# Optimization experiments

Hardware: AMD Instinct MI355X
Metric: run time of the kernel (lower is better)

Reference implementation:

```python
"""Hybrid bidirectional encoder block (Hymba-style parallel head groups), one layer, two request batches.

Inputs:
  x_prompt (BATCH, SEQ, D_MODEL), x_sample (DEC_BATCH, DEC_SEQ, D_MODEL)
  p_prompt (DEPTH, BATCH, SEQ, PLE_DIM), p_sample (DEPTH, DEC_BATCH, DEC_SEQ, PLE_DIM)
  shared per-layer weights stacked over DEPTH, plus a final RMSNorm gain.
Outputs: (y_prompt (BATCH, SEQ, D_MODEL), y_sample (DEC_BATCH, DEC_SEQ, D_MODEL)).

Per layer: RMSNorm -> one combined input projection whose columns are split between
(a) windowed GQA with per-head sink logit and ALiBi (|t-s| <= 128, banded 128-blocks) and
(b) bidirectional multi-head latent attention (low-rank q / kv, decoupled rotary key);
per-group output RMSNorm, concatenation, one output projection, residual add;
RMSNorm -> SwiGLU FFN -> residual add; sigmoid-gated per-layer input embedding added;
final RMSNorm.
"""
import jax, jax.numpy as jnp
from jax import lax
import numpy as np

D_MODEL = 1024
BATCH = 2
SEQ = 16384
DEPTH = 1
DEC_BATCH = 8
DEC_SEQ = 4096

PLE_DIM = 256
BLOCK = 128
WINDOW = 128
SWA_HEADS = 8
SWA_KV_HEADS = 2
SWA_GROUP = SWA_HEADS // SWA_KV_HEADS
SWA_HEAD_DIM = 64
MLA_HEADS = 8
MLA_NOPE_DIM = 64
MLA_ROPE_DIM = 32
MLA_V_DIM = 64
MLA_Q_RANK = 256
MLA_KV_RANK = 128
ROPE_THETA = 10000.0
D_FF = 2816
EPS = 1e-6
NEG_INF = -1e30

SWA_Q_W = SWA_HEADS * SWA_HEAD_DIM
SWA_KV_W = SWA_KV_HEADS * SWA_HEAD_DIM
SWA_OUT_W = SWA_HEADS * SWA_HEAD_DIM
MLA_OUT_W = MLA_HEADS * MLA_V_DIM
MIX_W = SWA_OUT_W + MLA_OUT_W
OFF_Q = 0
OFF_K = OFF_Q + SWA_Q_W
OFF_V = OFF_K + SWA_KV_W
OFF_CQ = OFF_V + SWA_KV_W
OFF_CKV = OFF_CQ + MLA_Q_RANK
OFF_KR = OFF_CKV + MLA_KV_RANK
IN_W = OFF_KR + MLA_ROPE_DIM


def rmsnorm(x, g):
    xf = x.astype(jnp.float32)
    r = lax.rsqrt(jnp.mean(xf * xf, axis=-1, keepdims=True) + EPS)
    return (xf * r).astype(x.dtype) * g


def alibi_slopes():
    s = 2.0 ** (-8.0 * np.arange(1, SWA_HEADS + 1, dtype=np.float32) / SWA_HEADS)
    return jnp.asarray(s, dtype=jnp.float32).reshape(SWA_KV_HEADS, SWA_GROUP)


def rope(x):
    S, D = x.shape[1], x.shape[-1]
    half = D // 2
    inv = ROPE_THETA ** (-jnp.arange(half, dtype=jnp.float32) / half)
    ang = jnp.arange(S, dtype=jnp.float32)[:, None] * inv[None, :]
    shape = (S,) + (1,) * (x.ndim - 3) + (half,)
    cos = jnp.cos(ang).reshape(shape).astype(x.dtype)
    sin = jnp.sin(ang).reshape(shape).astype(x.dtype)
    x1, x2 = x[..., :half], x[..., half:]
    return jnp.concatenate([x1 * cos - x2 * sin, x2 * cos + x1 * sin], axis=-1)


def swa_attention(q, k, v, sink):
    """Windowed GQA, |t-s| <= WINDOW, ALiBi bias, per-head sink logit.
    q (B,S,SWA_HEADS,Dh); k,v (B,S,SWA_KV_HEADS,Dh); sink (SWA_HEADS,). Returns (B,S,SWA_OUT_W)."""
    B, S = q.shape[0], q.shape[1]
    nb = S // BLOCK
    qb = q.reshape(B, nb, BLOCK, SWA_KV_HEADS, SWA_GROUP, SWA_HEAD_DIM)
    pad = ((0, 0), (BLOCK, BLOCK), (0, 0), (0, 0))
    kp = jnp.pad(k, pad).reshape(B, nb + 2, BLOCK, SWA_KV_HEADS, SWA_HEAD_DIM)
    vp = jnp.pad(v, pad).reshape(B, nb + 2, BLOCK, SWA_KV_HEADS, SWA_HEAD_DIM)
    kb = jnp.concatenate([kp[:, :-2], kp[:, 1:-1], kp[:, 2:]], axis=2)
    vb = jnp.concatenate([vp[:, :-2], vp[:, 1:-1], vp[:, 2:]], axis=2)
    s = jnp.einsum('bnqkgd,bnckd->bnkgqc', qb, kb).astype(jnp.float32) * (SWA_HEAD_DIM ** -0.5)
    a = jnp.arange(BLOCK)[:, None]
    c = jnp.arange(3 * BLOCK)[None, :]
    rel = c - BLOCK - a
    key_pos = jnp.arange(nb)[:, None] * BLOCK + jnp.arange(3 * BLOCK)[None, :] - BLOCK
    valid = (jnp.abs(rel) <= WINDOW)[None] & ((key_pos >= 0) & (key_pos < S))[:, None, :]
    dist = jnp.abs(rel).astype(jnp.float32)
    s = s - alibi_slopes()[:, :, None, None] * dist
    s = jnp.where(valid[None, :, None, None], s, NEG_INF)
    sink_b = sink.astype(jnp.float32).reshape(SWA_KV_HEADS, SWA_GROUP)[:, :, None, None]
    m = jnp.maximum(jnp.max(s, axis=-1, keepdims=True), sink_b)
    e = jnp.exp(s - m)
    den = jnp.sum(e, axis=-1, keepdims=True) + jnp.exp(sink_b - m)
    o = jnp.einsum('bnkgqc,bnckd->bnqkgd', (e / den).astype(v.dtype), vb)
    return o.reshape(B, S, SWA_OUT_W)


def mla_attention(q_nope, q_rope, k_nope, k_rope, v):
    """Bidirectional MLA, dense over all keys, swept in 128-query blocks.
    q_nope (B,S,H,64) q_rope (B,S,H,32) k_nope (B,S,H,64) k_rope (B,S,32) v (B,S,H,64)."""
    B, S = q_nope.shape[0], q_nope.shape[1]
    nb = S // BLOCK
    scale = (MLA_NOPE_DIM + MLA_ROPE_DIM) ** -0.5

    def to_blocks(t):
        return jnp.moveaxis(t.reshape((B, nb, BLOCK) + t.shape[2:]), 1, 0)

    def one_block(qs):
        qn, qr = qs
        s = jnp.einsum('bqhd,bshd->bhqs', qn, k_nope) + jnp.einsum('bqhd,bsd->bhqs', qr, k_rope)
        p = jax.nn.softmax(s.astype(jnp.float32) * scale, axis=-1)
        return jnp.einsum('bhqs,bshd->bqhd', p.astype(v.dtype), v)

    o = lax.map(one_block, (to_blocks(q_nope), to_blocks(q_rope)))
    return jnp.moveaxis(o, 0, 1).reshape(B, S, MLA_OUT_W)


def encoder_layer(h, p_i, g_mix, w_in, g_cq, w_uq, g_ckv, w_ukv, sink, g_swa_out, g_mla_out, w_o,
                  g_ffn, w_ffn_gate, w_ffn_up, w_ffn_down, g_ple, w_ple_gate, w_ple_proj):
    B, S = h.shape[0], h.shape[1]
    n = rmsnorm(h, g_mix)
    proj = n @ w_in
    q = proj[..., OFF_Q:OFF_K].reshape(B, S, SWA_HEADS, SWA_HEAD_DIM)
    k = proj[..., OFF_K:OFF_V].reshape(B, S, SWA_KV_HEADS, SWA_HEAD_DIM)
    v = proj[..., OFF_V:OFF_CQ].reshape(B, S, SWA_KV_HEADS, SWA_HEAD_DIM)
    o_swa = swa_attention(q, k, v, sink)
    c_q = rmsnorm(proj[..., OFF_CQ:OFF_CKV], g_cq)
    qm = (c_q @ w_uq).reshape(B, S, MLA_HEADS, MLA_NOPE_DIM + MLA_ROPE_DIM)
    q_nope, q_rope = qm[..., :MLA_NOPE_DIM], rope(qm[..., MLA_NOPE_DIM:])
    c_kv = rmsnorm(proj[..., OFF_CKV:OFF_KR], g_ckv)
    kv = (c_kv @ w_ukv).reshape(B, S, MLA_HEADS, MLA_NOPE_DIM + MLA_V_DIM)
    k_nope, v_m = kv[..., :MLA_NOPE_DIM], kv[..., MLA_NOPE_DIM:]
    k_rope = rope(proj[..., OFF_KR:IN_W])
    o_mla = mla_attention(q_nope, q_rope, k_nope, k_rope, v_m)
    mix = jnp.concatenate([rmsnorm(o_swa, g_swa_out), rmsnorm(o_mla, g_mla_out)], axis=-1) @ w_o
    h = h + mix
    n2 = rmsnorm(h, g_ffn)
    h = h + (jax.nn.silu(n2 @ w_ffn_gate) * (n2 @ w_ffn_up)) @ w_ffn_down
    gate = jax.nn.sigmoid(rmsnorm(h, g_ple) @ w_ple_gate)
    h = h + gate * (p_i @ w_ple_proj)
    return h


def encoder(x, p, g_mix, w_in, g_cq, w_uq, g_ckv, w_ukv, sink, g_swa_out, g_mla_out, w_o,
            g_ffn, w_ffn_gate, w_ffn_up, w_ffn_down, g_ple, w_ple_gate, w_ple_proj, g_final):
    h = x
    for i in range(DEPTH):
        h = encoder_layer(h, p[i], g_mix[i], w_in[i], g_cq[i], w_uq[i], g_ckv[i], w_ukv[i], sink[i],
                          g_swa_out[i], g_mla_out[i], w_o[i], g_ffn[i], w_ffn_gate[i], w_ffn_up[i],
                          w_ffn_down[i], g_ple[i], w_ple_gate[i], w_ple_proj[i])
    return rmsnorm(h, g_final)


def setup_inputs(seed: int = 0) -> dict:
    key = jax.random.key(seed)
    ks = jax.random.split(key, 24)
    f32 = jnp.float32

    def w(k, shape, fan_in):
        return jax.random.normal(k, shape, f32) * (fan_in ** -0.5)

    def g(k, shape):
        return 1.0 + 0.01 * jax.random.normal(k, shape, f32)

    L = DEPTH
    return {
        "x_prompt": jax.random.normal(ks[0], (BATCH, SEQ, D_MODEL), f32),
        "x_sample": jax.random.normal(ks[1], (DEC_BATCH, DEC_SEQ, D_MODEL), f32),
        "p_prompt": jax.random.normal(ks[2], (DEPTH, BATCH, SEQ, PLE_DIM), f32),
        "p_sample": jax.random.normal(ks[3], (DEPTH, DEC_BATCH, DEC_SEQ, PLE_DIM), f32),
        "g_mix": g(ks[4], (L, D_MODEL)),
        "w_in": w(ks[5], (L, D_MODEL, IN_W), D_MODEL),
        "g_cq": g(ks[6], (L, MLA_Q_RANK)),
        "w_uq": w(ks[7], (L, MLA_Q_RANK, MLA_HEADS * (MLA_NOPE_DIM + MLA_ROPE_DIM)), MLA_Q_RANK),
        "g_ckv": g(ks[8], (L, MLA_KV_RANK)),
        "w_ukv": w(ks[9], (L, MLA_KV_RANK, MLA_HEADS * (MLA_NOPE_DIM + MLA_V_DIM)), MLA_KV_RANK),
        "sink": 0.5 * jax.random.normal(ks[10], (L, SWA_HEADS), f32),
        "g_swa_out": g(ks[11], (L, SWA_OUT_W)),
        "g_mla_out": g(ks[12], (L, MLA_OUT_W)),
        "w_o": w(ks[13], (L, MIX_W, D_MODEL), MIX_W),
        "g_ffn": g(ks[14], (L, D_MODEL)),
        "w_ffn_gate": w(ks[15], (L, D_MODEL, D_FF), D_MODEL),
        "w_ffn_up": w(ks[16], (L, D_MODEL, D_FF), D_MODEL),
        "w_ffn_down": w(ks[17], (L, D_FF, D_MODEL), D_FF),
        "g_ple": g(ks[18], (L, D_MODEL)),
        "w_ple_gate": w(ks[19], (L, D_MODEL, D_MODEL), D_MODEL),
        "w_ple_proj": w(ks[20], (L, PLE_DIM, D_MODEL), PLE_DIM),
        "g_final": g(ks[21], (D_MODEL,)),
    }


def reference(x_prompt, x_sample, p_prompt, p_sample, g_mix, w_in, g_cq, w_uq, g_ckv, w_ukv, sink,
              g_swa_out, g_mla_out, w_o, g_ffn, w_ffn_gate, w_ffn_up, w_ffn_down, g_ple, w_ple_gate,
              w_ple_proj, g_final):
    y_prompt = encoder(x_prompt, p_prompt, g_mix, w_in, g_cq, w_uq, g_ckv, w_ukv, sink, g_swa_out,
                       g_mla_out, w_o, g_ffn, w_ffn_gate, w_ffn_up, w_ffn_down, g_ple, w_ple_gate,
                       w_ple_proj, g_final)
    y_sample = encoder(x_sample, p_sample, g_mix, w_in, g_cq, w_uq, g_ckv, w_ukv, sink, g_swa_out,
                       g_mla_out, w_o, g_ffn, w_ffn_gate, w_ffn_up, w_ffn_down, g_ple, w_ple_gate,
                       w_ple_proj, g_final)
    return (y_prompt, y_sample)
```

## Files before the change

### kernel.hip

```cpp
#include <hip/hip_runtime.h>
#include <hip/hip_cooperative_groups.h>
#include <cstdio>
#include <cstdint>
namespace cg = cooperative_groups;

#ifndef PREFIX_K
#define PREFIX_K 0
#endif
#ifndef MULTI_LAUNCH
#define MULTI_LAUNCH 0
#endif

typedef unsigned short bf16_t;
typedef short bf16x8 __attribute__((ext_vector_type(8)));
typedef float f32x2 __attribute__((ext_vector_type(2)));
typedef float f32x4 __attribute__((ext_vector_type(4)));
typedef float f32x16 __attribute__((ext_vector_type(16)));
typedef unsigned u32x2 __attribute__((ext_vector_type(2)));
typedef unsigned u32x4 __attribute__((ext_vector_type(4)));
typedef __bf16 hbf16x2 __attribute__((ext_vector_type(2)));

#define DI __device__ __forceinline__

constexpr int T = 65536, TP = 32768;
constexpr float EPS = 1e-6f;
constexpr float LOG2E = 1.4426950408889634f;
constexpr float QSCALE_SWA = 0.125f * LOG2E;
constexpr float QSCALE_MLA = 0.10206207261596577f * LOG2E;
constexpr int NPHASE = 10;
constexpr int NTHR = 512;
constexpr int LDS_BYTES = 131072;

struct KArgs { const float* in[22]; float* out; unsigned char* ws; int ph_lo, ph_hi; };

struct Params {
    const float *x_p, *x_s, *p_p, *p_s;
    const float *g_mix, *w_in, *g_cq, *w_uq, *g_ckv, *w_ukv, *sink, *g_swa, *g_mla, *w_o, *g_ffn, *w_gate, *w_up, *w_down, *g_ple, *w_pg, *w_pp, *g_final;
    float* out;
    bf16_t *wt_in, *wt_uq, *wt_ukv, *wt_o, *wt_gu, *wt_d, *wt_pg, *wt_pp;
    float *rx, *rs_cq, *rs_ckv, *rs_oswa, *rs_omla, *rs_h1, *rs_h2, *rs_h3;
    f32x2* rope;
    bf16_t *xb, *cq, *ckv, *qm;
    bf16_t *o, *qs, *ks, *vst, *kr, *km, *vmt, *hb, *act, *pb, *ppb;
};

DI Params make_params(const KArgs& a) {
    Params p;
    const float* const* in = a.in;
    p.x_p = in[0]; p.x_s = in[1]; p.p_p = in[2]; p.p_s = in[3];
    p.g_mix = in[4]; p.w_in = in[5]; p.g_cq = in[6]; p.w_uq = in[7]; p.g_ckv = in[8]; p.w_ukv = in[9]; p.sink = in[10];
    p.g_swa = in[11]; p.g_mla = in[12]; p.w_o = in[13]; p.g_ffn = in[14]; p.w_gate = in[15]; p.w_up = in[16]; p.w_down = in[17];
    p.g_ple = in[18]; p.w_pg = in[19]; p.w_pp = in[20]; p.g_final = in[21];
    p.out = a.out;
    unsigned char* ws = a.ws; unsigned char* ob = (unsigned char*)a.out;
    constexpr size_t MB = (size_t)1 << 20;
    size_t off = 0;
    p.wt_in = (bf16_t*)(ws + off); off += (size_t)1280 * 1024 * 2;
    p.wt_uq = (bf16_t*)(ws + off); off += (size_t)768 * 256 * 2;
    p.wt_ukv = (bf16_t*)(ws + off); off += (size_t)1024 * 128 * 2;
    p.wt_o = (bf16_t*)(ws + off); off += (size_t)1024 * 1024 * 2;
    p.wt_gu = (bf16_t*)(ws + off); off += (size_t)5632 * 1024 * 2;
    p.wt_d = (bf16_t*)(ws + off); off += (size_t)1024 * 2816 * 2;
    p.wt_pg = (bf16_t*)(ws + off); off += (size_t)1024 * 1024 * 2;
    p.wt_pp = (bf16_t*)(ws + off); off += (size_t)1024 * 256 * 2;
    float* misc = (float*)(ws + 25 * MB);
    p.rx = misc; p.rs_cq = misc + T; p.rs_ckv = misc + 2 * T; p.rs_oswa = misc + 3 * T; p.rs_omla = misc + 4 * T; p.rs_h1 = misc + 5 * T; p.rs_h2 = misc + 6 * T; p.rs_h3 = misc + 7 * T;
    p.rope = (f32x2*)(ws + 27 * MB);
    p.o = (bf16_t*)(ws + 32 * MB); p.qs = (bf16_t*)(ws + 160 * MB); p.ks = (bf16_t*)(ws + 224 * MB); p.vst = (bf16_t*)(ws + 240 * MB);
    p.kr = (bf16_t*)(ws + 256 * MB); p.km = (bf16_t*)(ws + 264 * MB); p.vmt = (bf16_t*)(ws + 328 * MB);
    p.hb = (bf16_t*)(ws + 384 * MB); p.act = (bf16_t*)(ws + 32 * MB); p.pb = (bf16_t*)(ws + 32 * MB); p.ppb = (bf16_t*)(ws + 64 * MB);
    p.xb = (bf16_t*)(ob); p.cq = (bf16_t*)(ob + 128 * MB); p.ckv = (bf16_t*)(ob + 160 * MB); p.qm = (bf16_t*)(ob);
    return p;
}

DI unsigned cvt_pk(float lo, float hi) {
    f32x2 v = {lo, hi};
    hbf16x2 b = __builtin_convertvector(v, hbf16x2);
    return __builtin_bit_cast(unsigned, b);
}
DI void st_bf16x4(bf16_t* p, f32x4 v) { u32x2 w; w.x = cvt_pk(v[0], v[1]); w.y = cvt_pk(v[2], v[3]); *(u32x2*)p = w; }
DI bf16_t f2bf(float x) { unsigned u = __float_as_uint(x); u += 0x7fffu + ((u >> 16) & 1u); return (bf16_t)(u >> 16); }
DI void glds16(const void* g, void* l) { __builtin_amdgcn_global_load_lds((const unsigned*)g, (__attribute__((address_space(3))) unsigned*)l, 16, 0, 0); }
DI float fexp2(float x) { return __builtin_amdgcn_exp2f(x); }
DI void atomic_addf(float* p, float v) { unsafeAtomicAdd(p, v); }

constexpr int HT = 128 * 64;
DI int lds_byte(int r, int c) { const int st = (r >> 4) * 2 + (c >> 5), rr = r & 15, cc = c & 31, ob = rr * 64 + cc * 2; return st * 1024 + (ob ^ (((ob >> 9) & 1) << 5)); }
DI void stage_rc(int b, int& R, int& C) { const int st = b / 1024, sb = b % 1024, swz = sb ^ (((sb >> 9) & 1) << 5); R = (st >> 1) * 16 + swz / 64; C = (st & 1) * 32 + (swz % 64) / 2; }

DI void gemm256(f32x4 (&acc)[2][2][4][2], const bf16_t* A, int lda, const bf16_t* Bt, int ldb, int nt, unsigned char* smem, int tid_in) {
    bf16_t* shm = (bf16_t*)smem;
    int tid = tid_in; asm volatile("" : "+v"(tid));
    const int wid = __builtin_amdgcn_readfirstlane(tid >> 6), lane = tid & 63, wr = wid >> 2, wc = wid & 3, fr = lane & 15, fq = lane >> 4;
    int R0, C0, R1, C1; stage_rc(tid * 16, R0, C0); stage_rc(tid * 16 + 8192, R1, C1);
    const unsigned oa0 = (unsigned)(R0 * lda + C0), oa1 = (unsigned)(R1 * lda + C1), ob0 = (unsigned)(R0 * ldb + C0), ob1 = (unsigned)(R1 * ldb + C1);
    const size_t ha = (size_t)128 * lda, hb = (size_t)128 * ldb;
#define SA(b, h) (shm + ((b) * 2 + (h)) * HT)
#define SB(b, h) (shm + (4 + (b) * 2 + (h)) * HT)
#define STAGE_A(P, h, kt) do { const bf16_t* g_ = A + (h) * ha + (size_t)(kt) * 64; glds16(g_ + oa0, (char*)(P) + tid * 16); glds16(g_ + oa1, (char*)(P) + tid * 16 + 8192); } while (0)
#define STAGE_B(P, h, kt) do { const bf16_t* g_ = Bt + (h) * hb + (size_t)(kt) * 64; glds16(g_ + ob0, (char*)(P) + tid * 16); glds16(g_ + ob1, (char*)(P) + tid * 16 + 8192); } while (0)
#define LDA(dst, b, h) for (int m = 0; m < 4; ++m) for (int k = 0; k < 2; ++k) dst[m][k] = *reinterpret_cast<const bf16x8*>((char*)SA(b, h) + lds_byte(wr * 64 + m * 16 + fr, k * 32 + fq * 8))
#define LDB(dst, b, h) for (int n = 0; n < 2; ++n) for (int k = 0; k < 2; ++k) dst[n][k] = *reinterpret_cast<const bf16x8*>((char*)SB(b, h) + lds_byte(wc * 32 + n * 16 + fr, k * 32 + fq * 8))
#define MMA(ai, bj, At_, Bt_) do { __builtin_amdgcn_s_setprio(1); \
    for (int m = 0; m < 4; ++m) for (int n = 0; n < 2; ++n) for (int k = 0; k < 2; ++k) \
        acc[ai][bj][m][n] = __builtin_amdgcn_mfma_f32_16x16x32_bf16(Bt_[n][k], At_[m][k], acc[ai][bj][m][n], 0, 0, 0); \
    __builtin_amdgcn_s_setprio(0); } while (0)
#define WAIT_V(n) asm volatile("s_waitcnt vmcnt(" #n ")" ::: "memory")
#define WAIT_L(n) asm volatile("s_waitcnt lgkmcnt(" #n ")" ::: "memory")
#define BAR __builtin_amdgcn_s_barrier()
#define SCHED __builtin_amdgcn_sched_barrier(0)
    bf16x8 At[4][2], B0[2][2], B1[2][2];
    STAGE_B(SB(0, 0), 0, 0); STAGE_A(SA(0, 0), 0, 0);
    STAGE_B(SB(0, 1), 1, 0); STAGE_A(SA(0, 1), 1, 0);
    if (wr == 1) BAR;
    WAIT_V(4); BAR;
    STAGE_B(SB(1, 0), 0, 1); STAGE_A(SA(1, 0), 0, 1); STAGE_B(SB(1, 1), 1, 1);
    WAIT_V(6); BAR;
#pragma unroll 1
    for (int t = 0; t < nt - 2; t += 2) {
        LDB(B0, 0, 0); SCHED; LDA(At, 0, 0); STAGE_A(SA(1, 1), 1, t + 1);
        WAIT_L(8); BAR; WAIT_L(0); MMA(0, 0, At, B0); BAR; SCHED;
        LDB(B1, 0, 1); STAGE_B(SB(0, 0), 0, t + 2);
        BAR; WAIT_L(0); MMA(0, 1, At, B1); BAR;
        LDA(At, 0, 1); STAGE_A(SA(0, 0), 0, t + 2);
        BAR; WAIT_L(0); MMA(1, 0, At, B0); BAR; SCHED;
        STAGE_B(SB(0, 1), 1, t + 2);
        WAIT_V(6); BAR; MMA(1, 1, At, B1); BAR;
        LDB(B0, 1, 0); SCHED; LDA(At, 1, 0); STAGE_A(SA(0, 1), 1, t + 2);
        WAIT_L(8); BAR; WAIT_L(0); MMA(0, 0, At, B0); BAR; SCHED;
        LDB(B1, 1, 1); STAGE_B(SB(1, 0), 0, t + 3);
        BAR; WAIT_L(0); MMA(0, 1, At, B1); BAR;
        LDA(At, 1, 1); STAGE_A(SA(1, 0), 0, t + 3);
        BAR; WAIT_L(0); MMA(1, 0, At, B0); BAR; SCHED;
        STAGE_B(SB(1, 1), 1, t + 3);
        WAIT_V(6); BAR; MMA(1, 1, At, B1); BAR;
    }
    { LDB(B0, 0, 0); LDA(At, 0, 0); STAGE_A(SA(1, 1), 1, nt - 1);
      BAR; WAIT_L(0); MMA(0, 0, At, B0); BAR;
      LDB(B1, 0, 1); BAR; WAIT_L(0); MMA(0, 1, At, B1); BAR;
      LDA(At, 0, 1); WAIT_V(4); BAR; WAIT_L(0); MMA(1, 0, At, B0); MMA(1, 1, At, B1); BAR; }
    { LDB(B0, 1, 0); LDA(At, 1, 0); WAIT_V(2); BAR; WAIT_L(0); MMA(0, 0, At, B0); BAR;
      LDB(B1, 1, 1); WAIT_V(0); BAR; WAIT_L(0); MMA(0, 1, At, B1); BAR;
      LDA(At, 1, 1); BAR; WAIT_L(0); MMA(1, 0, At, B0); MMA(1, 1, At, B1); BAR; }
    if (wr == 0) BAR;
#undef SA
#undef SB
#undef STAGE_A
#undef STAGE_B
#undef LDA
#undef LDB
#undef MMA
#undef WAIT_V
#undef WAIT_L
#undef BAR
#undef SCHED
}

DI void tile_decode(int L, int nN, int& pm, int& pn) {
    const int q = (256 * nN) >> 3, xcd = L & 7, off = L >> 3;
    const int wgid = xcd * q + off, nig = 8 * nN, gid = wgid / nig, rem = wgid % nig;
// ... 183 lines not shown
#pragma unroll
                    for (int bj = 0; bj < 2; ++bj) {
                        const int head = pn * 2 + bj;
                        if (wc < 2) {
#pragma unroll
                            for (int n = 0; n < 2; ++n) st_bf16x4(p.km + (size_t)row * 512 + head * 64 + wc * 32 + n * 16 + 4 * fq, acc[ai][bj][m][n] * r);
                        } else {
                            bf16_t* vb = p.vmt + (size_t)(row - s) * 512 + (size_t)head * 64 * S + s;
#pragma unroll
                            for (int n = 0; n < 2; ++n)
#pragma unroll
                                for (int j = 0; j < 4; ++j) vb[(size_t)((wc - 2) * 32 + n * 16 + 4 * fq + j) * S] = f2bf(acc[ai][bj][m][n][j] * r);
                        }
                    }
                } }
        }
    }
}

DI bf16x8 pack8(const f32x16& x, int s8) {
    u32x4 w;
    w.x = cvt_pk(x[s8 + 0], x[s8 + 1]); w.y = cvt_pk(x[s8 + 2], x[s8 + 3]); w.z = cvt_pk(x[s8 + 4], x[s8 + 5]); w.w = cvt_pk(x[s8 + 6], x[s8 + 7]);
    return __builtin_bit_cast(bf16x8, w);
}

template <bool SWA>
DI void attn_item(const Params& p, unsigned char* smem, int tid, int tok0, int S, int head, int qb) {
    constexpr int NQ = SWA ? 4 : 6;
    constexpr int STG = 20480;
    const int w = tid >> 6, lane = tid & 63, r = lane & 31, h = lane >> 5;
    const int krow = (r & 3) | ((r & 4) << 1) | ((r & 8) >> 1) | (r & 16);
    const int kswz = (krow >> 1) & 7, krswz = (krow >> 2) & 3, vswz = (r >> 1) & 7;
    const int qpos = qb * 256 + w * 32 + r;
    const int q_tok = tok0 + qpos;
    bf16x8 qf[NQ];
    {
        const bf16_t* qptr = SWA ? p.qs + (size_t)q_tok * 512 + head * 64 : p.qm + (size_t)q_tok * 768 + head * 96;
#pragma unroll
        for (int ks = 0; ks < NQ; ++ks) qf[ks] = *(const bf16x8*)(qptr + ks * 16 + h * 8);
    }
    const int ldk = SWA ? 128 : 512;
    const bf16_t* kn_base = SWA ? p.ks + (size_t)tok0 * 128 + (head >> 2) * 64 : p.km + (size_t)tok0 * 512 + head * 64;
    const bf16_t* kr_base = p.kr + (size_t)tok0 * 32;
    const bf16_t* vt_base = SWA ? p.vst + (size_t)tok0 * 128 + (size_t)(head >> 2) * 64 * S : p.vmt + (size_t)tok0 * 512 + (size_t)head * 64 * S;
    int kt0 = 0, kt1 = S >> 6;
    if (SWA) { int lo = qb * 256 - 128, hi = qb * 256 + 384; lo = lo < 0 ? 0 : lo; hi = hi > S ? S : hi; kt0 = lo >> 6; kt1 = hi >> 6; }
    float slope2 = 0.f, mrun = -1e30f, lrun = 0.f;
    if (SWA) { slope2 = exp2f(-(float)(head + 1)) * LOG2E; mrun = p.sink[head] * LOG2E; lrun = h == 0 ? 1.f : 0.f; }

    f32x16 o0, o1;
#pragma unroll
    for (int i = 0; i < 16; ++i) { o0[i] = 0.f; o1[i] = 0.f; }

    auto stage = [&](int kt, int buf) {
        unsigned char* sb = smem + buf * STG;
        const int key0 = kt * 64;
        const int row = tid >> 3, ch = (tid & 7) ^ ((tid >> 4) & 7);
        glds16(kn_base + (size_t)(key0 + row) * ldk + ch * 8, sb + tid * 16);
        glds16(vt_base + (size_t)row * S + key0 + ch * 8, sb + 8192 + tid * 16);
        if (!SWA && tid < 256) {
            const int row4 = tid >> 2, c4 = (tid & 3) ^ ((row4 >> 2) & 3);
            glds16(kr_base + (size_t)(key0 + row4) * 32 + c4 * 8, sb + 16384 + tid * 16);
        }
    };

    stage(kt0, 0);
    for (int kt = kt0; kt < kt1; ++kt) {
        const int buf = (kt - kt0) & 1;
        asm volatile("s_waitcnt vmcnt(0)" ::: "memory");
        __syncthreads();
        if (kt + 1 < kt1) stage(kt + 1, buf ^ 1);
        const int key0 = kt * 64;
        bool active = true;
        if (SWA) { const int q0w = qb * 256 + w * 32; active = !(key0 > q0w + 31 + 128 || key0 + 63 < q0w - 128); }
        if (active) {
            const unsigned char* sb = smem + buf * STG;
            f32x16 s0, s1;
#pragma unroll
            for (int i = 0; i < 16; ++i) { s0[i] = 0.f; s1[i] = 0.f; }
#pragma unroll
            for (int ks = 0; ks < 4; ++ks) {
                const int co = ((2 * ks + h) ^ kswz) * 16;
                const bf16x8 a0 = *(const bf16x8*)(sb + krow * 128 + co);
                const bf16x8 a1 = *(const bf16x8*)(sb + (32 + krow) * 128 + co);
                s0 = __builtin_amdgcn_mfma_f32_32x32x16_bf16(a0, qf[ks], s0, 0, 0, 0);
                s1 = __builtin_amdgcn_mfma_f32_32x32x16_bf16(a1, qf[ks], s1, 0, 0, 0);
            }
            if (!SWA) {
#pragma unroll
                for (int ks = 0; ks < 2; ++ks) {
                    const int co = ((2 * ks + h) ^ krswz) * 16;
                    const bf16x8 a0 = *(const bf16x8*)(sb + 16384 + krow * 64 + co);
                    const bf16x8 a1 = *(const bf16x8*)(sb + 16384 + (32 + krow) * 64 + co);
                    s0 = __builtin_amdgcn_mfma_f32_32x32x16_bf16(a0, qf[NQ - 2 + ks], s0, 0, 0, 0);
                    s1 = __builtin_amdgcn_mfma_f32_32x32x16_bf16(a1, qf[NQ - 2 + ks], s1, 0, 0, 0);
                }
            }
            if (SWA) {
#pragma unroll
                for (int i = 0; i < 16; ++i) {
                    const int kidx = (i & 3) + 4 * ((i >> 2) & 1) + 8 * h + 16 * ((i >> 3) & 1);
                    const int d0 = key0 + kidx - qpos, d1 = d0 + 32;
                    const int a0 = d0 < 0 ? -d0 : d0, a1 = d1 < 0 ? -d1 : d1;
                    s0[i] = a0 <= 128 ? s0[i] - slope2 * (float)a0 : -1e30f;
                    s1[i] = a1 <= 128 ? s1[i] - slope2 * (float)a1 : -1e30f;
                }
            }
            float mx = fmaxf(s0[0], s1[0]);
#pragma unroll
            for (int i = 1; i < 16; ++i) mx = fmaxf(fmaxf(mx, s0[i]), s1[i]);
            mx = fmaxf(mx, __shfl_xor(mx, 32));
            if (__any(mx > mrun + 6.0f)) {
                const float mnew = fmaxf(mrun, mx);
                const float alpha = fexp2(mrun - mnew);
                mrun = mnew; lrun *= alpha;
#pragma unroll
                for (int i = 0; i < 16; ++i) { o0[i] *= alpha; o1[i] *= alpha; }
            }
            float ps = 0.f;
#pragma unroll
            for (int i = 0; i < 16; ++i) { s0[i] = fexp2(s0[i] - mrun); s1[i] = fexp2(s1[i] - mrun); ps += s0[i] + s1[i]; }
            lrun += ps;
            const unsigned char* sv = sb + 8192 + r * 128;
#pragma unroll
            for (int blk = 0; blk < 2; ++blk)
#pragma unroll
                for (int s = 0; s < 2; ++s) {
                    const bf16x8 pf = pack8(blk ? s1 : s0, 8 * s);
                    const int co = ((4 * blk + 2 * s + h) ^ vswz) * 16;
                    const bf16x8 v0 = *(const bf16x8*)(sv + co);
                    const bf16x8 v1 = *(const bf16x8*)(sv + 32 * 128 + co);
                    o0 = __builtin_amdgcn_mfma_f32_32x32x16_bf16(v0, pf, o0, 0, 0, 0);
                    o1 = __builtin_amdgcn_mfma_f32_32x32x16_bf16(v1, pf, o1, 0, 0, 0);
                }
        }
    }
    const float l = lrun + __shfl_xor(lrun, 32);
    const float inv = 1.0f / l;
    bf16_t* orow = p.o + (size_t)q_tok * 1024 + (SWA ? 0 : 512) + head * 64;
    float ss = 0.f;
#pragma unroll
    for (int g = 0; g < 4; ++g) {
        const f32x4 v0 = {o0[4 * g] * inv, o0[4 * g + 1] * inv, o0[4 * g + 2] * inv, o0[4 * g + 3] * inv};
        const f32x4 v1 = {o1[4 * g] * inv, o1[4 * g + 1] * inv, o1[4 * g + 2] * inv, o1[4 * g + 3] * inv};
        ss += sumsq4(v0) + sumsq4(v1);
        st_bf16x4(orow + 8 * g + 4 * h, v0);
        st_bf16x4(orow + 32 + 8 * g + 4 * h, v1);
    }
    ss += __shfl_xor(ss, 32);
    if (h == 0) atomic_addf((SWA ? p.rs_oswa : p.rs_omla) + q_tok, ss);
    __syncthreads();
}

__device__ void phase3(const Params& p, unsigned char* smem, int tid) {
    for (int I = blockIdx.x; I < 4096; I += gridDim.x) {
        if (I < 1024) {
            const int rnd = I >> 8, B = I & 255, xcd = B & 7, slot = B >> 3;
            const int combo = xcd + 8 * (rnd >> 1), qb = (rnd & 1) * 32 + slot;
            attn_item<false>(p, smem, tid, (combo >> 3) * 16384, 16384, combo & 7, qb);
        } else if (I < 2048) {
            const int J = I - 1024, rnd = J >> 8, B = J & 255, xcd = B & 7, slot = B >> 3;
            const int combo = xcd * 8 + rnd * 2 + (slot >> 4), qb = slot & 15;
            attn_item<false>(p, smem, tid, TP + (combo >> 3) * 4096, 4096, combo & 7, qb);
        } else {
            const int J = I - 2048, head = J >> 8, tb = (J & 255) * 256;
            int tok0, S;
            if (tb < TP) { tok0 = (tb >> 14) << 14; S = 16384; } else { tok0 = TP + (((tb - TP) >> 12) << 12); S = 4096; }
            attn_item<true>(p, smem, tid, tok0, S, head, (tb - tok0) >> 8);
        }
    }
}

__device__ void phase4(const Params& p, unsigned char* smem, int tid) {
    const int wid = __builtin_amdgcn_readfirstlane(tid >> 6), lane = tid & 63, wr = wid >> 2, wc = wid & 3, fr0 = lane & 15, fq0 = lane >> 4;
    for (int L = blockIdx.x; L < 256 * 4; L += gridDim.x) {
        int pm, pn; tile_decode(L, 4, pm, pn);
        f32x4 acc[2][2][4][2]; zero_acc(acc);
        const bf16_t* A = p.o + (size_t)pm * 256 * 1024; const bf16_t* B = p.wt_o + (size_t)pn * 256 * 1024;
        gemm256(acc, A, 1024, B, 1024, 8, smem, tid);
        { EPI_LANES();

#pragma unroll
        for (int ai = 0; ai < 2; ++ai)
#pragma unroll
            for (int m = 0; m < 4; ++m) {
                asm volatile("" ::: "memory");
                const int row = pm * 256 + ai * 128 + wr * 64 + m * 16 + fr;
                const float f = sqrtf((p.rs_omla[row] * (1.0f / 512.0f) + EPS) / (p.rs_oswa[row] * (1.0f / 512.0f) + EPS));
#pragma unroll
                for (int bj = 0; bj < 2; ++bj)
#pragma unroll
                    for (int n = 0; n < 2; ++n) acc[ai][bj][m][n] *= f;
            } }
        gemm256(acc, A + 512, 1024, B + 512, 1024, 8, smem, tid);
        { EPI_LANES();

#pragma unroll
        for (int ai = 0; ai < 2; ++ai)
#pragma unroll
            for (int m = 0; m < 4; ++m) {
                asm volatile("" ::: "memory");
                const int row = pm * 256 + ai * 128 + wr * 64 + m * 16 + fr;
                const float rm = 1.0f / sqrtf(p.rs_omla[row] * (1.0f / 512.0f) + EPS);
                const float* xr = row < TP ? p.x_p + (size_t)row * 1024 : p.x_s + (size_t)(row - TP) * 1024;
                float ss = 0.f;
#pragma unroll
                for (int bj = 0; bj < 2; ++bj)
#pragma unroll
                    for (int n = 0; n < 2; ++n) {
                        const int col = pn * 256 + bj * 128 + wc * 32 + n * 16 + 4 * fq;
                        const f32x4 hv = *(const f32x4*)(xr + col) + acc[ai][bj][m][n] * rm;
                        ss += sumsq4(hv);
                        st_bf16x4(p.hb + (size_t)row * 1024 + col, hv);
                    }
                ss = row_sumsq_reduce(ss);
                if (fq == 0) atomic_addf(p.rs_h1 + row, ss);
            } }
    }
}

__device__ void phase5(const Params& p, unsigned char* smem, int tid) {
    const int wid = __builtin_amdgcn_readfirstlane(tid >> 6), lane = tid & 63, wr = wid >> 2, wc = wid & 3, fr0 = lane & 15, fq0 = lane >> 4;
    for (int L = blockIdx.x; L < 256 * 22; L += gridDim.x) {
        int pm, pn; tile_decode(L, 22, pm, pn);
        f32x4 acc[2][2][4][2]; zero_acc(acc);
        gemm256(acc, p.hb + (size_t)pm * 256 * 1024, 1024, p.wt_gu + (size_t)pn * 256 * 1024, 1024, 16, smem, tid);
        { EPI_LANES();

#pragma unroll
        for (int ai = 0; ai < 2; ++ai)
#pragma unroll
            for (int m = 0; m < 4; ++m) {
                asm volatile("" ::: "memory");
                const int row = pm * 256 + ai * 128 + wr * 64 + m * 16 + fr;
                const float r = 1.0f / sqrtf(p.rs_h1[row] * (1.0f / 1024.0f) + EPS);
#pragma unroll
                for (int n = 0; n < 2; ++n) {
                    f32x4 a;
#pragma unroll
                    for (int j = 0; j < 4; ++j) { const float g = acc[ai][0][m][n][j] * r, u = acc[ai][1][m][n][j] * r; a[j] = g * u / (1.0f + __expf(-g)); }
                    st_bf16x4(p.act + (size_t)row * 2816 + pn * 128 + wc * 32 + n * 16 + 4 * fq, a);
                }
            } }
    }
}

__device__ void phase6(const Params& p, unsigned char* smem, int tid) {
    const int wid = __builtin_amdgcn_readfirstlane(tid >> 6), lane = tid & 63, wr = wid >> 2, wc = wid & 3, fr0 = lane & 15, fq0 = lane >> 4;
    for (int L = blockIdx.x; L < 256 * 4; L += gridDim.x) {
        int pm, pn; tile_decode(L, 4, pm, pn);
        f32x4 acc[2][2][4][2]; zero_acc(acc);
        gemm256(acc, p.act + (size_t)pm * 256 * 2816, 2816, p.wt_d + (size_t)pn * 256 * 2816, 2816, 44, smem, tid);
        { EPI_LANES();

#pragma unroll
        for (int ai = 0; ai < 2; ++ai)
#pragma unroll
            for (int m = 0; m < 4; ++m) {
                asm volatile("" ::: "memory");
                const int row = pm * 256 + ai * 128 + wr * 64 + m * 16 + fr;
                float ss = 0.f;
#pragma unroll
                for (int bj = 0; bj < 2; ++bj)
#pragma unroll
                    for (int n = 0; n < 2; ++n) {
                        const int col = pn * 256 + bj * 128 + wc * 32 + n * 16 + 4 * fq;
                        bf16_t* hp = p.hb + (size_t)row * 1024 + col;
                        const f32x4 hv = ld_bf16x4(hp) + acc[ai][bj][m][n];
                        ss += sumsq4(hv);
                        st_bf16x4(hp, hv);
                    }
                ss = row_sumsq_reduce(ss);
                if (fq == 0) atomic_addf(p.rs_h2 + row, ss);
            } }
    }
}

__device__ void phase_pb(const Params& p, int tid) {
    const int gt = blockIdx.x * NTHR + tid, nt = gridDim.x * NTHR;
    for (int idx = gt; idx < T * 64; idx += nt) {
        const int row = idx >> 6, c = (idx & 63) * 4;
        const float* pr = row < TP ? p.p_p + (size_t)row * 256 : p.p_s + (size_t)(row - TP) * 256;
        st_bf16x4(p.pb + (size_t)row * 256 + c, *(const f32x4*)(pr + c));
    }
}

__device__ void phase8(const Params& p, unsigned char* smem, int tid) {
    const int wid = __builtin_amdgcn_readfirstlane(tid >> 6), lane = tid & 63, wr = wid >> 2, wc = wid & 3, fr0 = lane & 15, fq0 = lane >> 4;
    for (int L = blockIdx.x; L < 256 * 4; L += gridDim.x) {
        int pm, pn; tile_decode(L, 4, pm, pn);
        f32x4 acc[2][2][4][2]; zero_acc(acc);
        gemm256(acc, p.pb + (size_t)pm * 256 * 256, 256, p.wt_pp + (size_t)pn * 256 * 256, 256, 4, smem, tid);
        { EPI_LANES();

#pragma unroll
        for (int ai = 0; ai < 2; ++ai)
#pragma unroll
            for (int m = 0; m < 4; ++m) {
                asm volatile("" ::: "memory");
                const int row = pm * 256 + ai * 128 + wr * 64 + m * 16 + fr;
#pragma unroll
                for (int bj = 0; bj < 2; ++bj)
#pragma unroll
                    for (int n = 0; n < 2; ++n) st_bf16x4(p.ppb + (size_t)row * 1024 + pn * 256 + bj * 128 + wc * 32 + n * 16 + 4 * fq, acc[ai][bj][m][n]);
            } }
        zero_acc(acc);
        gemm256(acc, p.hb + (size_t)pm * 256 * 1024, 1024, p.wt_pg + (size_t)pn * 256 * 1024, 1024, 16, smem, tid);
        { EPI_LANES();

#pragma unroll
        for (int ai = 0; ai < 2; ++ai)
#pragma unroll
            for (int m = 0; m < 4; ++m) {
                asm volatile("" ::: "memory");
                const int row = pm * 256 + ai * 128 + wr * 64 + m * 16 + fr;
                const float r = 1.0f / sqrtf(p.rs_h2[row] * (1.0f / 1024.0f) + EPS);
                float ss = 0.f;
#pragma unroll
                for (int bj = 0; bj < 2; ++bj)
#pragma unroll
                    for (int n = 0; n < 2; ++n) {
                        const int col = pn * 256 + bj * 128 + wc * 32 + n * 16 + 4 * fq;
                        float* op = p.out + (size_t)row * 1024 + col;
                        f32x4 hv = ld_bf16x4(p.hb + (size_t)row * 1024 + col);
                        const f32x4 pp = ld_bf16x4(p.ppb + (size_t)row * 1024 + col);
#pragma unroll
                        for (int j = 0; j < 4; ++j) { const float gt = 1.0f / (1.0f + __expf(-acc[ai][bj][m][n][j] * r)); hv[j] += gt * pp[j]; }
                        ss += sumsq4(hv);
                        *(f32x4*)op = hv;
                    }
                ss = row_sumsq_reduce(ss);
                if (fq == 0) atomic_addf(p.rs_h3 + row, ss);
            } }
    }
}

__device__ void phase9(const Params& p, int tid) {
    const int gt = blockIdx.x * NTHR + tid, nt = gridDim.x * NTHR;
    for (int idx = gt; idx < T * 256; idx += nt) {
        const int row = idx >> 8, c = (idx & 255) * 4;
        const float r = 1.0f / sqrtf(p.rs_h3[row] * (1.0f / 1024.0f) + EPS);
        float* op = p.out + (size_t)row * 1024 + c;
        const f32x4 g = *(const f32x4*)(p.g_final + c);
        *(f32x4*)op = *(const f32x4*)op * r * g;
    }
}

__global__ void __launch_bounds__(512, 2) mega(KArgs ka) {
    extern __shared__ __attribute__((aligned(16))) unsigned char smem[];
    const int tid = threadIdx.x;
    const int lo = ka.ph_lo, hi = ka.ph_hi;
#define RUN_PHASE(N, CALL) if (lo <= N && N < hi) { { const Params p = make_params(ka); CALL; } if (N + 1 < hi) cg::this_grid().sync(); }
#define RUN_PRE(N, CALL) if (N < PREFIX_K) { { const Params p = make_params(ka); CALL; } cg::this_grid().sync(); }
#if PREFIX_K > 0
    RUN_PRE(0, phase0(p, smem, tid))
    RUN_PRE(1, phase1(p, smem, tid))
    RUN_PRE(2, phase2(p, smem, tid))
    RUN_PRE(3, phase3(p, smem, tid))
    RUN_PRE(4, phase4(p, smem, tid))
    RUN_PRE(5, phase5(p, smem, tid))
    RUN_PRE(6, phase6(p, smem, tid))
#endif
    RUN_PHASE(0, phase0(p, smem, tid))
    RUN_PHASE(1, phase1(p, smem, tid))
    RUN_PHASE(2, phase2(p, smem, tid))
    RUN_PHASE(3, phase3(p, smem, tid))
    RUN_PHASE(4, phase4(p, smem, tid))
    RUN_PHASE(5, phase5(p, smem, tid))
    RUN_PHASE(6, phase6(p, smem, tid))
    RUN_PHASE(7, phase_pb(p, tid))
    RUN_PHASE(8, phase8(p, smem, tid))
    RUN_PHASE(9, phase9(p, tid))
#undef RUN_PRE
#undef RUN_PHASE
}

extern "C" void kernel_launch(void* const* d_in, const int* in_sizes, int n_in, void* d_out, int out_size, void* d_ws, size_t ws_size, hipStream_t stream) {
    static int grid = 0;
    if (grid == 0) {
        int dev = 0, cus = 0, per_cu = 0;
        (void)hipGetDevice(&dev);
        (void)hipDeviceGetAttribute(&cus, hipDeviceAttributeMultiprocessorCount, dev);
        (void)hipFuncSetAttribute((const void*)mega, hipFuncAttributeMaxDynamicSharedMemorySize, LDS_BYTES);
        (void)hipOccupancyMaxActiveBlocksPerMultiprocessor(&per_cu, (const void*)mega, NTHR, LDS_BYTES);
        if (per_cu < 1) fprintf(stderr, "kernel_launch: occupancy query reports %d blocks per CU\n", per_cu);
        grid = cus;
        if (ws_size < ((size_t)512 << 20)) fprintf(stderr, "kernel_launch: workspace too small (%zu)\n", ws_size);
    }
    KArgs p{};
    for (int i = 0; i < 22; ++i) p.in[i] = (const float*)d_in[i];
    p.out = (float*)d_out; p.ws = (unsigned char*)d_ws;
#if MULTI_LAUNCH
    for (int ph = 0; ph < NPHASE; ++ph) {
        p.ph_lo = ph; p.ph_hi = ph + 1;
        hipLaunchKernelGGL(mega, dim3(grid), dim3(NTHR), LDS_BYTES, stream, p);
    }
#else
    p.ph_lo = 0; p.ph_hi = NPHASE;
    void* args[] = {&p};
    hipError_t e = hipLaunchCooperativeKernel((const void*)mega, dim3(grid), dim3(NTHR), args, LDS_BYTES, stream);
    if (e != hipSuccess) fprintf(stderr, "cooperative launch failed: %s (grid %d)\n", hipGetErrorString(e), grid);
#endif
}
```

Baseline: 4.750 ms.

## Process two 32-query blocks per wave in MLA attention to share K/V tiles

Adds a dedicated MLA attention routine in which each wave handles 64 queries (two 32-row sub-tiles) against each staged K/V tile, reusing every K and V LDS fragment for two MFMA streams. Work items for MLA drop from 2048 to 1024, each covering 512 queries, which halves K/V staging traffic per query. It also adds a templated single-block variant used only for probe configurations. The cost is roughly double accumulator register pressure, which could hurt occupancy, and fewer, larger work items, which may worsen load balance.

```diff
diff --git a/kernel.hip b/kernel.hip
--- a/kernel.hip
+++ b/kernel.hip
@@ -6,6 +6,9 @@
 
 #ifndef PREFIX_K
 #define PREFIX_K 0
+#endif
+#ifndef PROBE_V
+#define PROBE_V 0
 #endif
 #ifndef MULTI_LAUNCH
 #define MULTI_LAUNCH 0
@@ -495,18 +498,251 @@
     __syncthreads();
 }
 
+template <int V>
+DI void attn_mla_item(const Params& p, unsigned char* smem, int tid, int tok0, int S, int head, int qb) {
+    constexpr int STG = 20480;
+    const int w = __builtin_amdgcn_readfirstlane(tid >> 6), lane = tid & 63, r = lane & 31, h = lane >> 5;
+    const int krow = (r & 3) | ((r & 4) << 1) | ((r & 8) >> 1) | (r & 16);
+    const int kswz = (krow >> 1) & 7, krswz = (krow >> 2) & 3, vswz = (r >> 1) & 7;
+    const int q_tok = tok0 + qb * 256 + w * 32 + r;
+    bf16x8 qf[6];
+    {
+        const bf16_t* qptr = p.qm + (size_t)q_tok * 768 + head * 96;
+#pragma unroll
+        for (int ks = 0; ks < 6; ++ks) qf[ks] = *(const bf16x8*)(qptr + ks * 16 + h * 8);
+    }
+    const bf16_t* kn_base = p.km + (size_t)tok0 * 512 + head * 64;
+    const bf16_t* kr_base = p.kr + (size_t)tok0 * 32;
+    const bf16_t* vt_base = p.vmt + (size_t)tok0 * 512 + (size_t)head * 64 * S;
+    const int nt = S >> 6;
+    float mrun = -1e30f, lrun = 0.f;
+    f32x16 o0, o1;
+#pragma unroll
+    for (int i = 0; i < 16; ++i) { o0[i] = 0.f; o1[i] = 0.f; }
+
+    auto stage = [&](int kt, int buf) {
+        unsigned char* sb = smem + buf * STG;
+        const int key0 = kt * 64;
+        const int row = tid >> 3, ch = (tid & 7) ^ ((tid >> 4) & 7);
+        glds16(kn_base + (size_t)(key0 + row) * 512 + ch * 8, sb + tid * 16);
+        glds16(vt_base + (size_t)row * S + key0 + ch * 8, sb + 8192 + tid * 16);
+        if (w < 4) {
+            const int row4 = tid >> 2, c4 = (tid & 3) ^ ((row4 >> 2) & 3);
+            glds16(kr_base + (size_t)(key0 + row4) * 32 + c4 * 8, sb + 16384 + tid * 16);
+        }
+    };
+    auto qk_tile = [&](const unsigned char* sb, f32x16& d0, f32x16& d1) {
+#pragma unroll
+        for (int i = 0; i < 16; ++i) { d0[i] = 0.f; d1[i] = 0.f; }
+#pragma unroll
+        for (int ks = 0; ks < 4; ++ks) {
+            const int co = ((2 * ks + h) ^ kswz) * 16;
+            const bf16x8 a0 = *(const bf16x8*)(sb + krow * 128 + co);
+            const bf16x8 a1 = *(const bf16x8*)(sb + (32 + krow) * 128 + co);
+            d0 = __builtin_amdgcn_mfma_f32_32x32x16_bf16(a0, qf[ks], d0, 0, 0, 0);
+            d1 = __builtin_amdgcn_mfma_f32_32x32x16_bf16(a1, qf[ks], d1, 0, 0, 0);
+        }
+#pragma unroll
+        for (int ks = 0; ks < 2; ++ks) {
+            const int co = ((2 * ks + h) ^ krswz) * 16;
+            const bf16x8 a0 = *(const bf16x8*)(sb + 16384 + krow * 64 + co);
+            const bf16x8 a1 = *(const bf16x8*)(sb + 16384 + (32 + krow) * 64 + co);
+            d0 = __builtin_amdgcn_mfma_f32_32x32x16_bf16(a0, qf[4 + ks], d0, 0, 0, 0);
+            d1 = __builtin_amdgcn_mfma_f32_32x32x16_bf16(a1, qf[4 + ks], d1, 0, 0, 0);
+        }
+    };
+
+    asm volatile("s_waitcnt vmcnt(0)" ::: "memory");
+    stage(0, 0); stage(1, 1); stage(2, 2);
+    if (w < 4) asm volatile("s_waitcnt vmcnt(6)" ::: "memory"); else asm volatile("s_waitcnt vmcnt(4)" ::: "memory");
+    __builtin_amdgcn_s_barrier();
+    asm volatile("" ::: "memory");
+    f32x16 c0, c1;
+    qk_tile(smem, c0, c1);
+#pragma unroll 1
+    for (int t = 0; t < nt; ++t) {
+        if (t + 2 < nt) { if (w < 4) asm volatile("s_waitcnt vmcnt(3)" ::: "memory"); else asm volatile("s_waitcnt vmcnt(2)" ::: "memory"); }
+        else asm volatile("s_waitcnt vmcnt(0)" ::: "memory");
+        if (V != 2) __builtin_amdgcn_s_barrier();
+        asm volatile("" ::: "memory");
+        if (t + 3 < nt) stage(t + 3, (t + 3) & 3);
+        float mx = fmaxf(c0[0], c1[0]);
+#pragma unroll
+        for (int i = 1; i < 16; ++i) mx = fmaxf(fmaxf(mx, c0[i]), c1[i]);
+        if (V != 3 && __any(mx > mrun + 6.0f)) {
+            mx = fmaxf(mx, __shfl_xor(mx, 32));
+            const float mnew = fmaxf(mrun, mx);
+            const float alpha = fexp2(mrun - mnew);
+            mrun = mnew; lrun *= alpha;
+#pragma unroll
+            for (int i = 0; i < 16; ++i) { o0[i] *= alpha; o1[i] *= alpha; }
+        }
+        f32x16 n0, n1;
+        qk_tile(smem + ((t + 1) & 3) * STG, n0, n1);
+        float ps = 0.f;
+#pragma unroll
+        for (int i = 0; i < 16; ++i) { if (V != 1) { c0[i] = fexp2(c0[i] - mrun); c1[i] = fexp2(c1[i] - mrun); ps += c0[i] + c1[i]; } }
+        lrun += ps;
+        const unsigned char* sv = smem + (t & 3) * STG + 8192 + r * 128;
+#pragma unroll
+        for (int blk = 0; blk < 2; ++blk)
+#pragma unroll
+            for (int s = 0; s < 2; ++s) {
+                const bf16x8 pf = pack8(blk ? c1 : c0, 8 * s);
+                const int co = ((4 * blk + 2 * s + h) ^ vswz) * 16;
+                const bf16x8 v0 = *(const bf16x8*)(sv + co);
+                const bf16x8 v1 = *(const bf16x8*)(sv + 32 * 128 + co);
+                o0 = __builtin_amdgcn_mfma_f32_32x32x16_bf16(v0, pf, o0, 0, 0, 0);
+                o1 = __builtin_amdgcn_mfma_f32_32x32x16_bf16(v1, pf, o1, 0, 0, 0);
+            }
+        c0 = n0; c1 = n1;
+    }
+    const float l = lrun + __shfl_xor(lrun, 32);
+    const float inv = 1.0f / l;
+    bf16_t* orow = p.o + (size_t)q_tok * 1024 + 512 + head * 64;
+    float ss = 0.f;
+#pragma unroll
+    for (int g = 0; g < 4; ++g) {
+        const f32x4 v0 = {o0[4 * g] * inv, o0[4 * g + 1] * inv, o0[4 * g + 2] * inv, o0[4 * g + 3] * inv};
+        const f32x4 v1 = {o1[4 * g] * inv, o1[4 * g + 1] * inv, o1[4 * g + 2] * inv, o1[4 * g + 3] * inv};
+        ss += sumsq4(v0) + sumsq4(v1);
+        st_bf16x4(orow + 8 * g + 4 * h, v0);
+        st_bf16x4(orow + 32 + 8 * g + 4 * h, v1);
+    }
+    ss += __shfl_xor(ss, 32);
+    if (h == 0) atomic_addf(p.rs_omla + q_tok, ss);
+    __syncthreads();
+}
+
+DI void attn_mla2_item(const Params& p, unsigned char* smem, int tid, int tok0, int S, int head, int qb) {
+    constexpr int STG = 20480;
+    const int w = __builtin_amdgcn_readfirstlane(tid >> 6), lane = tid & 63, r = lane & 31, h = lane >> 5;
+    const int krow = (r & 3) | ((r & 4) << 1) | ((r & 8) >> 1) | (r & 16);
+    const int kswz = (krow >> 1) & 7, krswz = (krow >> 2) & 3, vswz = (r >> 1) & 7;
+    const int q_tok = tok0 + qb * 512 + w * 64 + r;
+    bf16x8 qa[6], qc[6];
+    {
+        const bf16_t* qptr = p.qm + (size_t)q_tok * 768 + head * 96;
+#pragma unroll
+        for (int ks = 0; ks < 6; ++ks) { qa[ks] = *(const bf16x8*)(qptr + ks * 16 + h * 8); qc[ks] = *(const bf16x8*)(qptr + 32 * 768 + ks * 16 + h * 8); }
+    }
+    const bf16_t* kn_base = p.km + (size_t)tok0 * 512 + head * 64;
+    const bf16_t* kr_base = p.kr + (size_t)tok0 * 32;
+    const bf16_t* vt_base = p.vmt + (size_t)tok0 * 512 + (size_t)head * 64 * S;
+    const int nt = S >> 6;
+    float mA = -1e30f, lA = 0.f, mB = -1e30f, lB = 0.f;
+    f32x16 oa0, oa1, ob0, ob1;
+#pragma unroll
+    for (int i = 0; i < 16; ++i) { oa0[i] = 0.f; oa1[i] = 0.f; ob0[i] = 0.f; ob1[i] = 0.f; }
+
+    auto stage = [&](int kt, int buf) {
+        unsigned char* sb = smem + buf * STG;
+        const int key0 = kt * 64;
+        const int row = tid >> 3, ch = (tid & 7) ^ ((tid >> 4) & 7);
+        glds16(kn_base + (size_t)(key0 + row) * 512 + ch * 8, sb + tid * 16);
+        glds16(vt_base + (size_t)row * S + key0 + ch * 8, sb + 8192 + tid * 16);
+        if (w < 4) {
+            const int row4 = tid >> 2, c4 = (tid & 3) ^ ((row4 >> 2) & 3);
+            glds16(kr_base + (size_t)(key0 + row4) * 32 + c4 * 8, sb + 16384 + tid * 16);
+        }
+    };
+
+    asm volatile("s_waitcnt vmcnt(0)" ::: "memory");
+    stage(0, 0); stage(1, 1); stage(2, 2);
+#pragma unroll 1
+    for (int t = 0; t < nt; ++t) {
+        if (t + 2 < nt) { if (w < 4) asm volatile("s_waitcnt vmcnt(6)" ::: "memory"); else asm volatile("s_waitcnt vmcnt(4)" ::: "memory"); }
+        else if (t + 1 < nt) { if (w < 4) asm volatile("s_waitcnt vmcnt(3)" ::: "memory"); else asm volatile("s_waitcnt vmcnt(2)" ::: "memory"); }
+        else asm volatile("s_waitcnt vmcnt(0)" ::: "memory");
+        __builtin_amdgcn_s_barrier();
+        asm volatile("" ::: "memory");
+        if (t + 3 < nt) stage(t + 3, (t + 3) & 3);
+        const unsigned char* sb = smem + (t & 3) * STG;
+        const unsigned char* sv = sb + 8192 + r * 128;
+#pragma unroll
+        for (int blk = 0; blk < 2; ++blk) {
+            f32x16 as, bs;
+#pragma unroll
+            for (int i = 0; i < 16; ++i) { as[i] = 0.f; bs[i] = 0.f; }
+#pragma unroll
+            for (int ks = 0; ks < 4; ++ks) {
+                const bf16x8 kf = *(const bf16x8*)(sb + (32 * blk + krow) * 128 + ((2 * ks + h) ^ kswz) * 16);
+                as = __builtin_amdgcn_mfma_f32_32x32x16_bf16(kf, qa[ks], as, 0, 0, 0);
+                bs = __builtin_amdgcn_mfma_f32_32x32x16_bf16(kf, qc[ks], bs, 0, 0, 0);
+            }
+#pragma unroll
+            for (int ks = 0; ks < 2; ++ks) {
+                const bf16x8 kf = *(const bf16x8*)(sb + 16384 + (32 * blk + krow) * 64 + ((2 * ks + h) ^ krswz) * 16);
+                as = __builtin_amdgcn_mfma_f32_32x32x16_bf16(kf, qa[4 + ks], as, 0, 0, 0);
+                bs = __builtin_amdgcn_mfma_f32_32x32x16_bf16(kf, qc[4 + ks], bs, 0, 0, 0);
+            }
+            float mxa = fmaxf(as[0], as[1]), mxb = fmaxf(bs[0], bs[1]);
+#pragma unroll
+            for (int i = 2; i < 16; i += 2) { mxa = fmaxf(fmaxf(mxa, as[i]), as[i + 1]); mxb = fmaxf(fmaxf(mxb, bs[i]), bs[i + 1]); }
+            if (__any(mxa > mA + 6.0f || mxb > mB + 6.0f)) {
+                mxa = fmaxf(mxa, __shfl_xor(mxa, 32)); mxb = fmaxf(mxb, __shfl_xor(mxb, 32));
+                const float na = fmaxf(mA, mxa), nb = fmaxf(mB, mxb);
+                const float fa = fexp2(mA - na), fb = fexp2(mB - nb);
+                mA = na; mB = nb; lA *= fa; lB *= fb;
+#pragma unroll
+                for (int i = 0; i < 16; ++i) { oa0[i] *= fa; oa1[i] *= fa; ob0[i] *= fb; ob1[i] *= fb; }
+            }
+            float psa = 0.f, psb = 0.f;
+#pragma unroll
+            for (int i = 0; i < 16; ++i) { as[i] = fexp2(as[i] - mA); psa += as[i]; bs[i] = fexp2(bs[i] - mB); psb += bs[i]; }
+            lA += psa; lB += psb;
+#pragma unroll
+            for (int s = 0; s < 2; ++s) {
+                const bf16x8 pa = pack8(as, 8 * s);
+                const bf16x8 pb = pack8(bs, 8 * s);
+                const int co = ((4 * blk + 2 * s + h) ^ vswz) * 16;
+                const bf16x8 v0 = *(const bf16x8*)(sv + co);
+                const bf16x8 v1 = *(const bf16x8*)(sv + 32 * 128 + co);
+                oa0 = __builtin_amdgcn_mfma_f32_32x32x16_bf16(v0, pa, oa0, 0, 0, 0);
+                oa1 = __builtin_amdgcn_mfma_f32_32x32x16_bf16(v1, pa, oa1, 0, 0, 0);
+                ob0 = __builtin_amdgcn_mfma_f32_32x32x16_bf16(v0, pb, ob0, 0, 0, 0);
+                ob1 = __builtin_amdgcn_mfma_f32_32x32x16_bf16(v1, pb, ob1, 0, 0, 0);
+            }
+        }
+    }
+#pragma unroll
+    for (int sub = 0; sub < 2; ++sub) {
+        const float lr = sub ? lB : lA;
+        const f32x16& x0 = sub ? ob0 : oa0; const f32x16& x1 = sub ? ob1 : oa1;
+        const float l = lr + __shfl_xor(lr, 32);
+        const float inv = 1.0f / l;
+        const int tok = q_tok + 32 * sub;
+        bf16_t* orow = p.o + (size_t)tok * 1024 + 512 + head * 64;
+        float ss = 0.f;
+#pragma unroll
+        for (int g = 0; g < 4; ++g) {
+            const f32x4 v0 = {x0[4 * g] * inv, x0[4 * g + 1] * inv, x0[4 * g + 2] * inv, x0[4 * g + 3] * inv};
+            const f32x4 v1 = {x1[4 * g] * inv, x1[4 * g + 1] * inv, x1[4 * g + 2] * inv, x1[4 * g + 3] * inv};
+            ss += sumsq4(v0) + sumsq4(v1);
+            st_bf16x4(orow + 8 * g + 4 * h, v0);
+            st_bf16x4(orow + 32 + 8 * g + 4 * h, v1);
+        }
+        ss += __shfl_xor(ss, 32);
+        if (h == 0) atomic_addf(p.rs_omla + tok, ss);
+    }
+    __syncthreads();
+}
+
+template <int V>
 __device__ void phase3(const Params& p, unsigned char* smem, int tid) {
-    for (int I = blockIdx.x; I < 4096; I += gridDim.x) {
-        if (I < 1024) {
+    for (int I = blockIdx.x; I < 3072; I += gridDim.x) {
+        if (I < 512) {
             const int rnd = I >> 8, B = I & 255, xcd = B & 7, slot = B >> 3;
-            const int combo = xcd + 8 * (rnd >> 1), qb = (rnd & 1) * 32 + slot;
-            attn_item<false>(p, smem, tid, (combo >> 3) * 16384, 16384, combo & 7, qb);
-        } else if (I < 2048) {
-            const int J = I - 1024, rnd = J >> 8, B = J & 255, xcd = B & 7, slot = B >> 3;
-            const int combo = xcd * 8 + rnd * 2 + (slot >> 4), qb = slot & 15;
-            attn_item<false>(p, smem, tid, TP + (combo >> 3) * 4096, 4096, combo & 7, qb);
+            const int combo = xcd + 8 * rnd, qb = slot;
+            if (V == 0) attn_mla2_item(p, smem, tid, (combo >> 3) * 16384, 16384, combo & 7, qb);
+            else { attn_mla_item<V>(p, smem, tid, (combo >> 3) * 16384, 16384, combo & 7, 2 * qb); attn_mla_item<V>(p, smem, tid, (combo >> 3) * 16384, 16384, combo & 7, 2 * qb + 1); }
+        } else if (I < 1024) {
+            const int J = I - 512, rnd = J >> 8, B = J & 255, xcd = B & 7, slot = B >> 3;
+            const int combo = xcd * 8 + rnd * 4 + (slot >> 3), qb = slot & 7;
+            if (V == 0) attn_mla2_item(p, smem, tid, TP + (combo >> 3) * 4096, 4096, combo & 7, qb);
+            else { attn_mla_item<V>(p, smem, tid, TP + (combo >> 3) * 4096, 4096, combo & 7, 2 * qb); attn_mla_item<V>(p, smem, tid, TP + (combo >> 3) * 4096, 4096, combo & 7, 2 * qb + 1); }
         } else {
-            const int J = I - 2048, head = J >> 8, tb = (J & 255) * 256;
+            const int J = I - 1024, head = J >> 8, tb = (J & 255) * 256;
             int tok0, S;
             if (tb < TP) { tok0 = (tb >> 14) << 14; S = 16384; } else { tok0 = TP + (((tb - TP) >> 12) << 12); S = 4096; }
             attn_item<true>(p, smem, tid, tok0, S, head, (tb - tok0) >> 8);
@@ -699,7 +935,7 @@
     RUN_PRE(0, phase0(p, smem, tid))
     RUN_PRE(1, phase1(p, smem, tid))
     RUN_PRE(2, phase2(p, smem, tid))
-    RUN_PRE(3, phase3(p, smem, tid))
+    RUN_PRE(3, phase3<PROBE_V>(p, smem, tid))
     RUN_PRE(4, phase4(p, smem, tid))
     RUN_PRE(5, phase5(p, smem, tid))
     RUN_PRE(6, phase6(p, smem, tid))
@@ -707,7 +943,7 @@
     RUN_PHASE(0, phase0(p, smem, tid))
     RUN_PHASE(1, phase1(p, smem, tid))
     RUN_PHASE(2, phase2(p, smem, tid))
-    RUN_PHASE(3, phase3(p, smem, tid))
+    RUN_PHASE(3, phase3<0>(p, smem, tid))
     RUN_PHASE(4, phase4(p, smem, tid))
     RUN_PHASE(5, phase5(p, smem, tid))
     RUN_PHASE(6, phase6(p, smem, tid))
```

Result: faster. 4.470 ms (-5.9%).
